# Performance work log

Measured on AMD Instinct MI355X. Metric: run time of the kernel, lower is better.

## Reference

```python
import jax
import jax.numpy as jnp
from jax import lax
import numpy as np

D_MODEL = 1024
BATCH = 8
SEQ = 4096
DEPTH = 2

A_HEADS = 4
A_DK = 64
A_DV = 64
B_HEADS = 8
B_GROUPS = 2
B_HPG = B_HEADS // B_GROUPS
B_DH = 64
C_HEADS = 4
C_DH = 64
MIX_WIDTH = A_HEADS * A_DV + B_HEADS * B_DH + C_HEADS * C_DH
D_FF = 4 * D_MODEL
ROPE_THETA = 500000.0
ROT_DIM = B_DH // 4
EPS = 1e-6
NEG_BIG = -1e30
POS_BIG = 1e30
TINY = 1e-30
HGRN_CHUNK = 64
CMP_BLOCK = 32
CMP_STRIDE = 16
CMP_HIDDEN = 128
SEL_BLOCK = 64
SEL_TOPK = 16
WINDOW = 512
NSA_QBLOCK = 64
FOX_QBLOCK = 128

IN_SPLIT = (
    A_HEADS * A_DK, A_HEADS * A_DK, A_HEADS * A_DV, A_HEADS * A_DV,
    B_HEADS * B_DH,
    B_GROUPS * B_DH, B_GROUPS * B_DH,
    B_GROUPS * B_DH, B_GROUPS * B_DH,
    B_GROUPS * B_DH, B_GROUPS * B_DH,
    3 * B_HEADS,
    C_HEADS * C_DH, C_HEADS * C_DH, C_HEADS * C_DH, C_HEADS,
)
IN_WIDTH = sum(IN_SPLIT)


def _rmsnorm(x, g):
    xf = x.astype(jnp.float32)
    var = jnp.mean(xf * xf, axis=-1, keepdims=True)
    return xf * lax.rsqrt(var + EPS) * g.astype(jnp.float32)


def _rope_partial(x, pos):
    half = ROT_DIM // 2
    inv_freq = jnp.power(jnp.float32(ROPE_THETA), -jnp.arange(0, ROT_DIM, 2, dtype=jnp.float32) / ROT_DIM)
    ang = pos.astype(jnp.float32)[:, None] * inv_freq[None, :]
    ang = ang.reshape((1, pos.shape[0]) + (1,) * (x.ndim - 3) + (half,))
    cos, sin = jnp.cos(ang), jnp.sin(ang)
    x1 = x[..., :half]
    x2 = x[..., half:ROT_DIM]
    return jnp.concatenate([x1 * cos - x2 * sin, x2 * cos + x1 * sin, x[..., ROT_DIM:]], axis=-1)


def _masked_softmax(logits, mask):
    logits = jnp.where(mask, logits.astype(jnp.float32), NEG_BIG)
    m = jnp.max(logits, axis=-1, keepdims=True)
    p = jnp.where(mask, jnp.exp(logits - m), 0.0)
    return p / jnp.maximum(jnp.sum(p, axis=-1, keepdims=True), TINY)


def _hgrn2(q, f_logit, i_val, g_out, lb, onorm_g):
    bsz, seq = q.shape[0], q.shape[1]
    lb = lb.reshape(A_HEADS, A_DK)
    z = f_logit.astype(jnp.float32).reshape(bsz, seq, A_HEADS, A_DK)
    f = lb + (1.0 - lb) * jax.nn.sigmoid(z)
    log_f = jnp.log(jnp.maximum(f, TINY))
    k = (1.0 - lb) * jax.nn.sigmoid(-z)
    qf = q.astype(jnp.float32).reshape(bsz, seq, A_HEADS, A_DK) * (A_DK ** -0.5)
    v = i_val.astype(jnp.float32).reshape(bsz, seq, A_HEADS, A_DV)
    n_chunks = seq // HGRN_CHUNK

    def to_chunks(t):
        return t.reshape(bsz, n_chunks, HGRN_CHUNK, A_HEADS, -1).transpose(1, 0, 3, 2, 4)

    causal = jnp.tril(jnp.ones((HGRN_CHUNK, HGRN_CHUNK), dtype=bool))

    def step(state, inp):
        qc, kc, vc, gc = inp
        G = jnp.cumsum(gc, axis=2)
        o_inter = jnp.einsum('bhtk,bhkv->bhtv', qc * jnp.exp(G), state)
        diff = G[:, :, :, None, :] - G[:, :, None, :, :]
        decay = jnp.exp(jnp.where(causal[:, :, None], diff, NEG_BIG))
        scores = jnp.einsum('bhtk,bhsk,bhtsk->bhts', qc, kc, decay)
        o_intra = jnp.einsum('bhts,bhsv->bhtv', scores, vc)
        g_last = G[:, :, -1:, :]
        k_dec = kc * jnp.exp(g_last - G)
        state = state * jnp.exp(g_last[:, :, 0, :])[..., None] + jnp.einsum('bhsk,bhsv->bhkv', k_dec, vc)
        return state, o_inter + o_intra

    state0 = jnp.zeros((bsz, A_HEADS, A_DK, A_DV), jnp.float32)
    _, o = lax.scan(step, state0, (to_chunks(qf), to_chunks(k), to_chunks(v), to_chunks(log_f)))
    o = o.transpose(1, 0, 3, 2, 4).reshape(bsz, seq, A_HEADS, A_DV)
    gate = jax.nn.silu(g_out.astype(jnp.float32)).reshape(bsz, seq, A_HEADS, A_DV)
    o = _rmsnorm(o, onorm_g) * gate
    return o.reshape(bsz, seq, A_HEADS * A_DV)


def _nsa(q, k_cmp, v_cmp, k_slc, v_slc, k_win, v_win, gates, qn_g, kn_g, cmp_pos, cmp_w1, cmp_w2):
    bsz, seq = q.shape[0], q.shape[1]
    pos = jnp.arange(seq)
    qh = _rope_partial(_rmsnorm(q.reshape(bsz, seq, B_GROUPS, B_HPG, B_DH), qn_g), pos) * (B_DH ** -0.5)
    ks = _rope_partial(_rmsnorm(k_slc.reshape(bsz, seq, B_GROUPS, B_DH), kn_g), pos)
    kw = _rope_partial(_rmsnorm(k_win.reshape(bsz, seq, B_GROUPS, B_DH), kn_g), pos)
    vs = v_slc.astype(jnp.float32).reshape(bsz, seq, B_GROUPS, B_DH)
    vw = v_win.astype(jnp.float32).reshape(bsz, seq, B_GROUPS, B_DH)

    n_sub = CMP_BLOCK // CMP_STRIDE
    n_cmp = seq // CMP_STRIDE - n_sub + 1

    def compress(t, which):
        sub = t.astype(jnp.float32).reshape(bsz, seq // CMP_STRIDE, CMP_STRIDE, B_GROUPS, B_DH)
        blocks = jnp.concatenate([sub[:, m:m + n_cmp] for m in range(n_sub)], axis=2)
        blocks = blocks + cmp_pos[which][None, None, :, None, :]
        flat = blocks.transpose(0, 1, 3, 2, 4).reshape(bsz, n_cmp, B_GROUPS, CMP_BLOCK * B_DH)
        hidden = jax.nn.gelu(flat @ cmp_w1[which])
        return hidden @ cmp_w2[which]

    cmp_end = jnp.arange(n_cmp) * CMP_STRIDE + CMP_BLOCK - 1
    kc = _rope_partial(_rmsnorm(compress(k_cmp.reshape(bsz, seq, B_GROUPS, B_DH), 0), kn_g), cmp_end)
    vc = compress(v_cmp.reshape(bsz, seq, B_GROUPS, B_DH), 1)

    n_sel = seq // SEL_BLOCK
    ci = np.arange(n_cmp)[:, None]
    sj = np.arange(n_sel)[None, :]
    c_start = ci * CMP_STRIDE
    overlap = jnp.asarray(((c_start <= sj * SEL_BLOCK + SEL_BLOCK - 1)
                           & (c_start + CMP_BLOCK - 1 >= sj * SEL_BLOCK)).astype(np.float32))
    topk = min(SEL_TOPK, n_sel)
    kb = ks.reshape(bsz, n_sel, SEL_BLOCK, B_GROUPS, B_DH).transpose(0, 3, 1, 2, 4)
    vb = vs.reshape(bsz, n_sel, SEL_BLOCK, B_GROUPS, B_DH).transpose(0, 3, 1, 2, 4)
    kw_pad = jnp.pad(kw, ((0, 0), (WINDOW, 0), (0, 0), (0, 0)))
    vw_pad = jnp.pad(vw, ((0, 0), (WINDOW, 0), (0, 0), (0, 0)))
    gate = jax.nn.sigmoid(gates.astype(jnp.float32)).reshape(bsz, seq, 3, B_GROUPS, B_HPG)
    b_idx = jnp.arange(bsz)[:, None, None, None]
    g_idx = jnp.arange(B_GROUPS)[None, :, None, None]
    sel_off = jnp.arange(SEL_BLOCK)
    win_off = jnp.arange(WINDOW + NSA_QBLOCK)
    blk_ids = jnp.arange(n_sel)

    def block_fn(blk):
        q0 = blk * NSA_QBLOCK
        t = q0 + jnp.arange(NSA_QBLOCK)
        qb = lax.dynamic_slice_in_dim(qh, q0, NSA_QBLOCK, axis=1)
        s_c = jnp.einsum('bqghd,bngd->bghqn', qb, kc)
        p_c = _masked_softmax(s_c, cmp_end[None, :] <= t[:, None])
        o_c = jnp.einsum('bghqn,bngd->bqghd', p_c, vc)
        imp = jnp.einsum('bghqn,nj->bgqj', p_c, overlap)
        cur = (t // SEL_BLOCK)[:, None]
        forced = (blk_ids[None, :] == 0) | (blk_ids[None, :] == cur) | (blk_ids[None, :] == cur - 1)
        imp = jnp.where(forced, POS_BIG, imp)
        imp = jnp.where(blk_ids[None, :] * SEL_BLOCK > t[:, None], NEG_BIG, imp)
        vals, idx = lax.top_k(imp, topk)
        k_sel = kb[b_idx, g_idx, idx]
        v_sel = vb[b_idx, g_idx, idx]
        s_s = jnp.einsum('bqghd,bgqkld->bghqkl', qb, k_sel).reshape(bsz, B_GROUPS, B_HPG, NSA_QBLOCK, topk * SEL_BLOCK)
        key_pos = idx[..., None] * SEL_BLOCK + sel_off
        m_s = (key_pos <= t[None, None, :, None, None]) & (vals > NEG_BIG * 0.5)[..., None]
        m_s = m_s.reshape(bsz, B_GROUPS, 1, NSA_QBLOCK, topk * SEL_BLOCK)
        p_s = _masked_softmax(s_s, m_s).reshape(bsz, B_GROUPS, B_HPG, NSA_QBLOCK, topk, SEL_BLOCK)
        o_s = jnp.einsum('bghqkl,bgqkld->bqghd', p_s, v_sel)
        kwb = lax.dynamic_slice_in_dim(kw_pad, q0, WINDOW + NSA_QBLOCK, axis=1)
        vwb = lax.dynamic_slice_in_dim(vw_pad, q0, WINDOW + NSA_QBLOCK, axis=1)
        kpos = q0 - WINDOW + win_off
        m_w = (kpos[None, :] >= 0) & (kpos[None, :] <= t[:, None]) & (kpos[None, :] > t[:, None] - WINDOW)
        s_w = jnp.einsum('bqghd,bkgd->bghqk', qb, kwb)
        p_w = _masked_softmax(s_w, m_w)
        o_w = jnp.einsum('bghqk,bkgd->bqghd', p_w, vwb)
        gb = lax.dynamic_slice_in_dim(gate, q0, NSA_QBLOCK, axis=1)
        return gb[:, :, 0, :, :, None] * o_c + gb[:, :, 1, :, :, None] * o_s + gb[:, :, 2, :, :, None] * o_w

    out = lax.map(block_fn, jnp.arange(seq // NSA_QBLOCK))
    return out.transpose(1, 0, 2, 3, 4, 5).reshape(bsz, seq, B_HEADS * B_DH)


def _fox(q, k, v, f_logit, qn_g, kn_g, fb):
    bsz, seq = q.shape[0], q.shape[1]
    qh = _rmsnorm(q.reshape(bsz, seq, C_HEADS, C_DH), qn_g) * (C_DH ** -0.5)
    kh = _rmsnorm(k.reshape(bsz, seq, C_HEADS, C_DH), kn_g)
    vh = v.astype(jnp.float32).reshape(bsz, seq, C_HEADS, C_DH)
    log_f = jax.nn.log_sigmoid(f_logit.astype(jnp.float32) + fb.astype(jnp.float32))
    c = jnp.cumsum(log_f, axis=1).transpose(0, 2, 1)
    kpos = jnp.arange(seq)

    def block_fn(blk):
        q0 = blk * FOX_QBLOCK
        t = q0 + jnp.arange(FOX_QBLOCK)
        qb = lax.dynamic_slice_in_dim(qh, q0, FOX_QBLOCK, axis=1)
        cq = lax.dynamic_slice_in_dim(c, q0, FOX_QBLOCK, axis=2)
        s = jnp.einsum('bqhd,bkhd->bhqk', qb, kh) + cq[..., None] - c[:, :, None, :]
        p = _masked_softmax(s, kpos[None, :] <= t[:, None])
        return jnp.einsum('bhqk,bkhd->bqhd', p, vh)

    out = lax.map(block_fn, jnp.arange(seq // FOX_QBLOCK))
    return out.transpose(1, 0, 2, 3, 4).reshape(bsz, seq, C_HEADS * C_DH)


def setup_inputs(seed: int = 0) -> dict:
    key = jax.random.key(seed)
    ks = jax.random.split(key, 17)

    def nrm(k, shape, scale):
        return jax.random.normal(k, shape, jnp.float32) * scale

    return {
        'x': nrm(ks[0], (BATCH, SEQ, D_MODEL), 1.0),
        'norm1_g': 1.0 + nrm(ks[1], (DEPTH, D_MODEL), 0.02),
        'w_in': nrm(ks[2], (DEPTH, D_MODEL, IN_WIDTH), D_MODEL ** -0.5),
        'hgrn_lb_logits': nrm(ks[3], (DEPTH, A_HEADS * A_DK), 0.1),
        'hgrn_onorm_g': 1.0 + nrm(ks[4], (DEPTH, A_DV), 0.02),
        'nsa_qn_g': 1.0 + nrm(ks[5], (DEPTH, B_DH), 0.02),
        'nsa_kn_g': 1.0 + nrm(ks[6], (DEPTH, B_DH), 0.02),
        'nsa_cmp_pos': nrm(ks[7], (DEPTH, 2, CMP_BLOCK, B_DH), 0.02),
        'nsa_cmp_w1': nrm(ks[8], (DEPTH, 2, CMP_BLOCK * B_DH, CMP_HIDDEN), (CMP_BLOCK * B_DH) ** -0.5),
# ... rest of the reference not shown
```

## Files before the change

### kernel.hip

```cpp
#include <hip/hip_runtime.h>
#include <hip/hip_cooperative_groups.h>
#include <stdint.h>
#include <cstdio>
namespace cg = cooperative_groups;

#ifndef MULTI_LAUNCH
#define MULTI_LAUNCH 0
#endif

typedef unsigned short bf16_t;
typedef short bf16x8 __attribute__((ext_vector_type(8)));
typedef float f32x4 __attribute__((ext_vector_type(4)));
typedef unsigned long long u64;
typedef __attribute__((address_space(3))) unsigned* ldsp_t;
typedef unsigned u32x16 __attribute__((ext_vector_type(16)));
#define DEVI __device__ __forceinline__

constexpr int T_TOK = 32768, SEQ = 4096, DM = 1024, DFF = 4096;
constexpr int PJ_LD = 3072;
constexpr int NW_IN = 3100, NW_IN_PAD = 3200;
constexpr int NPHASE = 15;

constexpr size_t OFF_WIN = 0;
constexpr size_t OFF_WO = OFF_WIN + (size_t)2 * NW_IN_PAD * 1024 * 2;
constexpr size_t OFF_WUP = OFF_WO + (size_t)2 * 1024 * 1024 * 2;
constexpr size_t OFF_WDN = OFF_WUP + (size_t)2 * 4096 * 1024 * 2;
constexpr size_t OFF_W1T = OFF_WDN + (size_t)2 * 4096 * 1024 * 2;
constexpr size_t OFF_W2T = OFF_W1T + (size_t)2 * 2 * 128 * 2048 * 2;
constexpr size_t OFF_CBIAS = OFF_W2T + (size_t)2 * 2 * 64 * 128 * 2;
constexpr size_t OFF_CTR = OFF_CBIAS + 2048;
constexpr size_t OFF_ROPE = OFF_CTR + 256;
constexpr size_t OFF_GATES = OFF_ROPE + (size_t)4096 * 16 * 4;
constexpr size_t OFF_FOXC = OFF_GATES + (size_t)T_TOK * 32 * 4;
constexpr size_t OFF_KC = OFF_FOXC + (size_t)8 * 4 * 4096 * 4;
constexpr size_t OFF_VCT = OFF_KC + (size_t)8 * 2 * 256 * 64 * 2;
constexpr size_t OFF_DECAY = OFF_VCT + (size_t)8 * 2 * 256 * 64 * 2;
constexpr size_t OFF_KVT = OFF_DECAY + (size_t)2048 * 64 * 4;
constexpr size_t OFF_ST = OFF_KVT + (size_t)2048 * 4096 * 4;
constexpr size_t OFF_ACT = OFF_ST + (size_t)2048 * 4096 * 2;
constexpr size_t OFF_BIG = OFF_ACT + (size_t)T_TOK * 1024 * 2;
constexpr size_t OFF_VT_IN_BIG = (size_t)T_TOK * PJ_LD * 2;
constexpr size_t OFF_ACT2 = OFF_BIG + (size_t)T_TOK * 4096 * 2;
constexpr size_t OFF_SSQ = OFF_ACT2 + (size_t)T_TOK * 1024 * 2;
constexpr size_t WS_NEED = OFF_SSQ + (size_t)T_TOK * 16 * 4;

constexpr int LDS_BYTES = 67584;

struct Params {
    const float *x, *norm1_g, *w_in, *lb_logits, *onorm_g, *nsa_qn_g, *nsa_kn_g, *cmp_pos, *cmp_w1, *cmp_w2,
        *fox_qn_g, *fox_kn_g, *fox_fb, *w_o, *norm2_g, *w_up, *w_down;
    float* out;
    char* ws;
};

DEVI unsigned pk2(float lo, float hi) { unsigned r; asm("v_cvt_pk_bf16_f32 %0, %1, %2" : "=v"(r) : "v"(lo), "v"(hi)); return r; }
DEVI bf16_t f2bf(float f) { return (bf16_t)(pk2(f, 0.f) & 0xffffu); }
DEVI float bf2f(bf16_t h) { return __uint_as_float(((unsigned)h) << 16); }
DEVI float bflo(unsigned u) { return __uint_as_float(u << 16); }
DEVI float bfhi(unsigned u) { return __uint_as_float(u & 0xffff0000u); }
DEVI f32x4 mfma(bf16x8 a, bf16x8 b, f32x4 c) { return __builtin_amdgcn_mfma_f32_16x16x32_bf16(a, b, c, 0, 0, 0); }
DEVI int otid() { int t; asm volatile("v_mov_b32 %0, %1" : "=v"(t) : "v"(threadIdx.x)); return t; }
DEVI float wave_sum(float v) {
#pragma unroll
    for (int o = 32; o >= 1; o >>= 1) v += __shfl_xor(v, o);
    return v;
}
DEVI bf16x8 mk8(unsigned a, unsigned b, unsigned c, unsigned d) {
    uint4 u = make_uint4(a, b, c, d);
    return *(bf16x8*)&u;
}
DEVI bf16x8 ld8(const bf16_t* p) { uint4 u = *(const uint4*)p; return *(bf16x8*)&u; }
DEVI bf16x8 ld4x2(const bf16_t* p0, const bf16_t* p1) {
    uint2 a = *(const uint2*)p0, b = *(const uint2*)p1;
    return mk8(a.x, a.y, b.x, b.y);
}

DEVI int win_colmap(int n) {
    if (n < 2304) return n;
    if (n < 3072) return n + 24;
    if (n < 3096) return n - 768;
    return n;
}
__device__ void transpose_tile(const float* __restrict__ src, int ld_src, bf16_t* __restrict__ dst, int ld_dst, int k0, int n0, int nvalid,
                               int colmode, float* tile) {
    const int tid = otid();
    for (int idx = tid; idx < 4096; idx += 256) {
        const int i = idx >> 6, j = idx & 63, n = n0 + j;
        float v = 0.f;
        if (n < nvalid) v = src[(size_t)(k0 + i) * ld_src + (colmode ? win_colmap(n) : n)];
        tile[i * 65 + j] = v;
    }
    __syncthreads();
    for (int idx = tid; idx < 4096; idx += 256) {
        const int j = idx >> 6, i = idx & 63;
        dst[(size_t)(n0 + j) * ld_dst + k0 + i] = f2bf(tile[i * 65 + j]);
    }
    __syncthreads();
}

__device__ void norm_phase(const float* __restrict__ xin, const float* __restrict__ g, bf16_t* __restrict__ hout) {
    const int tid = otid(); const int lane = tid & 63, w = tid >> 6;
    for (int row = blockIdx.x * 4 + w; row < T_TOK; row += gridDim.x * 4) {
        const float4* xr = (const float4*)(xin + (size_t)row * DM);
        float4 v[4]; float ss = 0.f;
#pragma unroll
        for (int i = 0; i < 4; ++i) { v[i] = xr[lane + 64 * i]; ss += v[i].x * v[i].x + v[i].y * v[i].y + v[i].z * v[i].z + v[i].w * v[i].w; }
        ss = wave_sum(ss);
        const float r = rsqrtf(ss * (1.0f / 1024.0f) + 1e-6f);
#pragma unroll
        for (int i = 0; i < 4; ++i) {
            const float4 gg = ((const float4*)g)[lane + 64 * i];
            uint2 o; o.x = pk2(v[i].x * r * gg.x, v[i].y * r * gg.y); o.y = pk2(v[i].z * r * gg.z, v[i].w * r * gg.w);
            *(uint2*)(hout + (size_t)row * DM + (lane + 64 * i) * 4) = o;
        }
    }
}

__device__ void prep_phase(const Params& p, char* lds) {
    float* tile = (float*)lds;
    if (blockIdx.x == 0 && otid() < 64) ((unsigned*)(p.ws + OFF_CTR))[otid()] = 0u;
    bf16_t* win_t = (bf16_t*)(p.ws + OFF_WIN); bf16_t* wo_t = (bf16_t*)(p.ws + OFF_WO);
    bf16_t* wup_t = (bf16_t*)(p.ws + OFF_WUP); bf16_t* wdn_t = (bf16_t*)(p.ws + OFF_WDN);
    bf16_t* w1t = (bf16_t*)(p.ws + OFF_W1T); bf16_t* w2t = (bf16_t*)(p.ws + OFF_W2T);
    const int J0 = 1600, J1 = J0 + 512, J2 = J1 + 2048, J3 = J2 + 2048, J4 = J3 + 256, J5 = J4 + 8, J6 = J5 + 128, J7 = J6 + 128;
    for (int job = blockIdx.x; job < J7; job += gridDim.x) {
        if (job < J0) { const int L = job / 800, r = job % 800, kt = r / 50, nt = r % 50;
            transpose_tile(p.w_in + (size_t)L * 1024 * NW_IN, NW_IN, win_t + (size_t)L * NW_IN_PAD * 1024, 1024, kt * 64, nt * 64, NW_IN, 1, tile);
        } else if (job < J1) { const int j = job - J0, L = j / 256, r = j % 256, kt = r / 16, nt = r % 16;
            transpose_tile(p.w_o + (size_t)L * 1024 * 1024, 1024, wo_t + (size_t)L * 1024 * 1024, 1024, kt * 64, nt * 64, 1024, 0, tile);
        } else if (job < J2) { const int j = job - J1, L = j / 1024, r = j % 1024, kt = r / 64, nt = r % 64;
            transpose_tile(p.w_up + (size_t)L * 1024 * 4096, 4096, wup_t + (size_t)L * 4096 * 1024, 1024, kt * 64, nt * 64, 4096, 0, tile);
        } else if (job < J3) { const int j = job - J2, L = j / 1024, r = j % 1024, kt = r / 16, nt = r % 16;
            transpose_tile(p.w_down + (size_t)L * 4096 * 1024, 1024, wdn_t + (size_t)L * 1024 * 4096, 4096, kt * 64, nt * 64, 1024, 0, tile);
        } else if (job < J4) { const int j = job - J3, lw = j / 64, r = j % 64, kt = r / 2, nt = r % 2;
            transpose_tile(p.cmp_w1 + (size_t)lw * 2048 * 128, 128, w1t + (size_t)lw * 128 * 2048, 2048, kt * 64, nt * 64, 128, 0, tile);
        } else if (job < J5) { const int j = job - J4, lw = j / 2, kt = j % 2;
            transpose_tile(p.cmp_w2 + (size_t)lw * 128 * 64, 64, w2t + (size_t)lw * 64 * 128, 128, kt * 64, 0, 64, 0, tile);
        } else if (job < J6) {
            const int t_ = otid(); const int o = (job - J5) * 4 + (t_ >> 6), lane = t_ & 63, lw = o >> 7, hid = o & 127;
            const float* pos = p.cmp_pos + (size_t)lw * 2048; const float* w1 = p.cmp_w1 + (size_t)lw * 2048 * 128 + hid;
            float s = 0.f;
            for (int k = lane; k < 2048; k += 64) s += pos[k] * w1[(size_t)k * 128];
            s = wave_sum(s);
            if (lane == 0) ((float*)(p.ws + OFF_CBIAS))[o] = s;
        } else {
            const int e = (job - J6) * 256 + otid(), pos = e >> 3, i = e & 7;
            const float invf[8] = {1.0f, 0.1939227432012558f, 0.03760603070259094f, 0.007292664609849453f, 0.0014142135623842478f,
                                   0.00027424818836152554f, 5.318296098266728e-05f, 1.0313386155758053e-05f};
            float fr = 1.0f;
#pragma unroll
            for (int q = 0; q < 8; ++q) if (i == q) fr = invf[q];
            const float ang = (float)pos * fr;
            const double a = (double)ang; const double n = rint(a * 0.15915494309189535); const float rr = (float)(a - n * 6.283185307179586);
            float* rt = (float*)(p.ws + OFF_ROPE);
            rt[pos * 16 + i] = __cosf(rr); rt[pos * 16 + 8 + i] = __sinf(rr);
        }
    }
    norm_phase(p.x, p.norm1_g, (bf16_t*)(p.ws + OFF_ACT));
}

enum { EPI_PROJ = 0, EPI_WO = 1, EPI_UP = 2, EPI_DOWN = 3 };

DEVI void proj_epilogue(const Params& p, int L, const f32x4 (&acc)[4][4], int m0w, int cc, int lane) {
    const int quad = lane >> 4, l15 = lane & 15;
    bf16_t* proj = (bf16_t*)(p.ws + OFF_BIG); bf16_t* VT = (bf16_t*)(p.ws + OFF_BIG + OFF_VT_IN_BIG);
    float* gates = (float*)(p.ws + OFF_GATES); const float* rope = (const float*)(p.ws + OFF_ROPE);
    if (cc > 48) return;
    int kind = 0, vidx = 0; const float* gain = nullptr; float scale = 1.f; bool dorope = false;
    if (cc >= 8 && cc < 12) { kind = 5; vidx = cc - 8; }
    else if (cc >= 16 && cc < 24) { kind = 1; gain = p.nsa_qn_g + L * 64; scale = 0.125f; dorope = true; }
    else if (cc == 28 || cc == 29 || cc == 32 || cc == 33) { kind = 1; gain = p.nsa_kn_g + L * 64; dorope = true; }
    else if (cc == 30 || cc == 31) { kind = 5; vidx = 4 + (cc - 30); }
    else if (cc == 34 || cc == 35) { kind = 5; vidx = 6 + (cc - 34); }
    else if (cc >= 36 && cc < 40) { kind = 1; gain = p.fox_qn_g + L * 64; scale = 0.125f; }
    else if (cc >= 40 && cc < 44) { kind = 1; gain = p.fox_kn_g + L * 64; }
    else if (cc >= 44 && cc < 48) { kind = 5; vidx = 8 + (cc - 44); }
    else if (cc == 48) kind = 6;
#pragma unroll
    for (int mi = 0; mi < 4; ++mi) {
        const int token = m0w + mi * 16 + l15, pos = token & 4095, bb = token >> 12;
        float v[4][4];
#pragma unroll
        for (int ni = 0; ni < 4; ++ni)
#pragma unroll
            for (int j = 0; j < 4; ++j) v[ni][j] = acc[mi][ni][j];
        if (kind == 6) {
#pragma unroll
            for (int ni = 0; ni < 2; ++ni)
#pragma unroll
                for (int j = 0; j < 4; ++j) { const int d = ni * 16 + quad * 4 + j;
                    if (d < 24) gates[(size_t)token * 32 + d] = 1.0f / (1.0f + __expf(-v[ni][j]));
                    else if (d < 28) gates[(size_t)token * 32 + d] = v[ni][j]; }
            continue;
        }
        if (kind == 1) {
            float ss = 0.f;
#pragma unroll
            for (int ni = 0; ni < 4; ++ni)
#pragma unroll
                for (int j = 0; j < 4; ++j) ss += v[ni][j] * v[ni][j];
            ss += __shfl_xor(ss, 16); ss += __shfl_xor(ss, 32);
            const float r = rsqrtf(ss * (1.0f / 64.0f) + 1e-6f);
#pragma unroll
            for (int ni = 0; ni < 4; ++ni) { const float4 gg = *(const float4*)(gain + ni * 16 + quad * 4);
                v[ni][0] *= r * gg.x; v[ni][1] *= r * gg.y; v[ni][2] *= r * gg.z; v[ni][3] *= r * gg.w; }
            if (dorope) {
                const float4 cs = *(const float4*)(rope + pos * 16 + (quad & 1) * 4), sn = *(const float4*)(rope + pos * 16 + 8 + (quad & 1) * 4);
                const float cv[4] = {cs.x, cs.y, cs.z, cs.w}, sv[4] = {sn.x, sn.y, sn.z, sn.w};
#pragma unroll
                for (int j = 0; j < 4; ++j) { const float xx = v[0][j], pp = __shfl_xor(xx, 32);
                    v[0][j] = (quad < 2) ? (xx * cv[j] - pp * sv[j]) : (xx * cv[j] + pp * sv[j]); }
            }
#pragma unroll
            for (int ni = 0; ni < 4; ++ni)
#pragma unroll
                for (int j = 0; j < 4; ++j) v[ni][j] *= scale;
        }
        if (kind == 5) {
#pragma unroll
            for (int ni = 0; ni < 4; ++ni)
#pragma unroll
                for (int j = 0; j < 4; ++j) { const int d = ni * 16 + quad * 4 + j;
                    VT[((size_t)(vidx * 8 + bb) * 64 + d) * 4096 + pos] = f2bf(v[ni][j]); }
        } else {
#pragma unroll
            for (int ni = 0; ni < 4; ++ni) { uint2 o; o.x = pk2(v[ni][0], v[ni][1]); o.y = pk2(v[ni][2], v[ni][3]);
                *(uint2*)(proj + (size_t)token * PJ_LD + cc * 64 + ni * 16 + quad * 4) = o; }
        }
    }
}

DEVI void g_load(uint4 (&RA)[4], uint4 (&RB)[4], const bf16_t* Ap, const bf16_t* Bp, int K, int KT) {
#pragma unroll
    for (int i = 0; i < 4; ++i) { RA[i] = *(const uint4*)(Ap + (size_t)(32 * i) * K + KT * 64); RB[i] = *(const uint4*)(Bp + (size_t)(32 * i) * K + KT * 64); }
}
DEVI void g_swrite(const uint4 (&RA)[4], const uint4 (&RB)[4], char* d_) {
#pragma unroll
    for (int i = 0; i < 4; ++i) { *(uint4*)(d_ + i * 4096) = RA[i]; *(uint4*)(d_ + 16384 + i * 4096) = RB[i]; }
}
DEVI void g_compute(const char* sA, f32x4 (&acc)[4][4], int wm, int wn, int quad, int l15) {
    const char* sB = sA + 16384;
#pragma unroll
    for (int ks = 0; ks < 2; ++ks) {
        bf16x8 af[4], bfr[4]; const int ch = ks * 4 + quad;
#pragma unroll
        for (int mi = 0; mi < 4; ++mi) { const int row = wm * 64 + mi * 16 + l15; af[mi] = *(const bf16x8*)(sA + row * 128 + ((ch ^ (row & 7)) << 4)); }
#pragma unroll
        for (int ni = 0; ni < 4; ++ni) { const int row = wn * 64 + ni * 16 + l15; bfr[ni] = *(const bf16x8*)(sB + row * 128 + ((ch ^ (row & 7)) << 4)); }
#pragma unroll
        for (int mi = 0; mi < 4; ++mi)
#pragma unroll
            for (int ni = 0; ni < 4; ++ni) acc[mi][ni] = mfma(bfr[ni], af[mi], acc[mi][ni]);
    }
}

DEVI float row_rstd(const float* ssq, int m) {
    const float4 a = *(const float4*)(ssq + (size_t)m * 16), b = *(const float4*)(ssq + (size_t)m * 16 + 4), c = *(const float4*)(ssq + (size_t)m * 16 + 8), d = *(const float4*)(ssq + (size_t)m * 16 + 12);
    const float t = ((a.x + a.y) + (a.z + a.w)) + ((b.x + b.y) + (b.z + b.w)) + ((c.x + c.y) + (c.z + c.w)) + ((d.x + d.y) + (d.z + d.w));
    return rsqrtf(t * (1.0f / 1024.0f) + 1e-6f);
}

template <int EPI>
__device__ void gemm_phase(const Params& p, int L, char* lds) {
    const bf16_t* A; const bf16_t* Bt; int K, nNt;
    if (EPI == EPI_PROJ) { A = (const bf16_t*)(p.ws + OFF_ACT); Bt = (const bf16_t*)(p.ws + OFF_WIN) + (size_t)L * NW_IN_PAD * 1024; K = 1024; nNt = 25; }
    else if (EPI == EPI_WO) { A = (const bf16_t*)(p.ws + OFF_ACT); Bt = (const bf16_t*)(p.ws + OFF_WO) + (size_t)L * 1024 * 1024; K = 1024; nNt = 8; }
    else if (EPI == EPI_UP) { A = (const bf16_t*)(p.ws + OFF_ACT2); Bt = (const bf16_t*)(p.ws + OFF_WUP) + (size_t)L * 4096 * 1024; K = 1024; nNt = 32; }
    else { A = (const bf16_t*)(p.ws + OFF_BIG); Bt = (const bf16_t*)(p.ws + OFF_WDN) + (size_t)L * 1024 * 4096; K = 4096; nNt = 8; }
    const int tid = otid(), lane = tid & 63, w = tid >> 6, quad = lane >> 4, l15 = lane & 15, wm = w >> 1, wn = w & 1;
    const int xcd = blockIdx.x & 7, loc = blockIdx.x >> 3, nloc = gridDim.x >> 3;
    const int nk = K / 64;
    for (int it = loc; it < 32 * nNt; it += nloc) {
        const int gsz = 8 * nNt, mloc = (it / gsz) * 8 + (it & 7), nloc_t = (it % gsz) >> 3;
        const int m0 = (xcd + 8 * mloc) * 128, n0 = nloc_t * 128;
        f32x4 acc[4][4];
#pragma unroll
        for (int a = 0; a < 4; ++a)
#pragma unroll
            for (int b = 0; b < 4; ++b) acc[a][b] = (f32x4){0.f, 0.f, 0.f, 0.f};
        u32x16 ra0, rb0, ra1, rb1;
        const int lrow = tid >> 3, lc = tid & 7;
        const bf16_t* Ap = A + (size_t)(m0 + lrow) * K + lc * 8;
        const bf16_t* Bp = Bt + (size_t)(n0 + lrow) * K + lc * 8;
        const int woff = lrow * 128 + ((lc ^ (lrow & 7)) << 4);
#define G_LD1(R, P, I, KT) { const uint4 t_ = *(const uint4*)((P) + (size_t)(32 * I) * K + (KT) * 64); R[4 * I] = t_.x; R[4 * I + 1] = t_.y; R[4 * I + 2] = t_.z; R[4 * I + 3] = t_.w; }
#define G_LOAD(RA, RB, KT) { G_LD1(RA, Ap, 0, KT) G_LD1(RB, Bp, 0, KT) G_LD1(RA, Ap, 1, KT) G_LD1(RB, Bp, 1, KT) G_LD1(RA, Ap, 2, KT) G_LD1(RB, Bp, 2, KT) G_LD1(RA, Ap, 3, KT) G_LD1(RB, Bp, 3, KT) }
#define G_SW1(R, D, I) *(uint4*)((D) + I * 4096) = make_uint4(R[4 * I], R[4 * I + 1], R[4 * I + 2], R[4 * I + 3]);
#define G_SWRITE(RA, RB, DST) { G_SW1(RA, DST, 0) G_SW1(RB, (DST) + 16384, 0) G_SW1(RA, DST, 1) G_SW1(RB, (DST) + 16384, 1) G_SW1(RA, DST, 2) G_SW1(RB, (DST) + 16384, 2) G_SW1(RA, DST, 3) G_SW1(RB, (DST) + 16384, 3) }
        G_LOAD(ra0, rb0, 0)
        G_LOAD(ra1, rb1, 1)
        G_SWRITE(ra0, rb0, lds + woff)
        __syncthreads();
#pragma unroll 1
        for (int kt = 0; kt < nk - 2; kt += 2) {
            G_LOAD(ra0, rb0, kt + 2)
            __builtin_amdgcn_sched_barrier(0);
            g_compute(lds, acc, wm, wn, quad, l15);
            G_SWRITE(ra1, rb1, lds + 32768 + woff)
            __syncthreads();
            G_LOAD(ra1, rb1, kt + 3)
            __builtin_amdgcn_sched_barrier(0);
            g_compute(lds + 32768, acc, wm, wn, quad, l15);
            G_SWRITE(ra0, rb0, lds + woff)
            __syncthreads();
        }
        g_compute(lds, acc, wm, wn, quad, l15);
        G_SWRITE(ra1, rb1, lds + 32768 + woff)
        __syncthreads();
        g_compute(lds + 32768, acc, wm, wn, quad, l15);
        __syncthreads();
#undef G_LOAD
#undef G_SWRITE
#undef G_LD1
#undef G_SW1
        if (EPI == EPI_PROJ) {
            if (L > 0) {
#pragma unroll
                for (int mi = 0; mi < 4; ++mi) { const float r = row_rstd((const float*)(p.ws + OFF_SSQ), m0 + wm * 64 + mi * 16 + l15);
#pragma unroll
                    for (int ni = 0; ni < 4; ++ni) acc[mi][ni] = acc[mi][ni] * r; }
            }
            proj_epilogue(p, L, acc, m0 + wm * 64, (n0 + wn * 64) >> 6, lane);
        } else if (EPI == EPI_UP) {
            bf16_t* hid = (bf16_t*)(p.ws + OFF_BIG);
#pragma unroll
            for (int mi = 0; mi < 4; ++mi) { const float r = row_rstd((const float*)(p.ws + OFF_SSQ), m0 + wm * 64 + mi * 16 + l15);
#pragma unroll
                for (int ni = 0; ni < 4; ++ni) { const int m = m0 + wm * 64 + mi * 16 + l15, n = n0 + wn * 64 + ni * 16 + quad * 4;
                    float a0 = fmaxf(acc[mi][ni][0] * r, 0.f), a1 = fmaxf(acc[mi][ni][1] * r, 0.f), a2 = fmaxf(acc[mi][ni][2] * r, 0.f), a3 = fmaxf(acc[mi][ni][3] * r, 0.f);
                    uint2 o; o.x = pk2(a0 * a0, a1 * a1); o.y = pk2(a2 * a2, a3 * a3);
                    *(uint2*)(hid + (size_t)m * DFF + n) = o; } }
        } else {
            const float* xin = (EPI == EPI_WO && L == 0) ? p.x : p.out;
            const bool emit = (EPI == EPI_WO) || (L + 1 < 2);
            const float* gn = (EPI == EPI_WO) ? (p.norm2_g + L * 1024) : (p.norm1_g + (L + 1 < 2 ? L + 1 : L) * 1024);
            bf16_t* hn = (bf16_t*)(p.ws + ((EPI == EPI_WO) ? OFF_ACT2 : OFF_ACT));
            float* ssq = (float*)(p.ws + OFF_SSQ);
#pragma unroll
            for (int mi = 0; mi < 4; ++mi) {
                const int m = m0 + wm * 64 + mi * 16 + l15; float ss = 0.f;
#pragma unroll
                for (int ni = 0; ni < 4; ++ni) { const int n = n0 + wn * 64 + ni * 16 + quad * 4;
                    float4 xv = *(const float4*)(xin + (size_t)m * DM + n);
                    xv.x += acc[mi][ni][0]; xv.y += acc[mi][ni][1]; xv.z += acc[mi][ni][2]; xv.w += acc[mi][ni][3];
                    *(float4*)(p.out + (size_t)m * DM + n) = xv;
                    if (emit) { const float4 gg = *(const float4*)(gn + n);
                        uint2 o; o.x = pk2(xv.x * gg.x, xv.y * gg.y); o.y = pk2(xv.z * gg.z, xv.w * gg.w);
                        *(uint2*)(hn + (size_t)m * DM + n) = o;
                        ss += (xv.x * xv.x + xv.y * xv.y) + (xv.z * xv.z + xv.w * xv.w); } }
                if (emit) { ss += __shfl_xor(ss, 16); ss += __shfl_xor(ss, 32);
                    if (quad == 0) ssq[(size_t)m * 16 + (n0 >> 7) * 2 + wn] = ss; }
            }
        }
    }
}

DEVI float hgrn_lb(const Params& p, int L, int hk) {
    if (L == 0) return 0.f;
    const float l0 = p.lb_logits[hk], l1 = p.lb_logits[256 + hk];
    return 1.0f / (1.0f + __expf(l0 - l1));
}

__device__ void hgrn_a_unit(const Params& p, int L, int u, char* lds) {
    const int tid = otid(), lane = tid & 63, w = tid >> 6, quad = lane >> 4, l15 = lane & 15;
    const int c = u & 63, h = (u >> 6) & 3, b = u >> 8;
    const bf16_t* proj = (const bf16_t*)(p.ws + OFF_BIG); const bf16_t* VT = (const bf16_t*)(p.ws + OFF_BIG + OFF_VT_IN_BIG);
    float* segtot = (float*)lds;
    bf16_t* KDt = (bf16_t*)(lds + 1024);
    const int k = tid & 63, seg = tid >> 6;
    const float lb = hgrn_lb(p, L, h * 64 + k);
    float gl[16], kkv[16]; float run = 0.f;
    const bf16_t* zp = proj + (size_t)(b * 4096 + c * 64 + seg * 16) * PJ_LD + 256 + h * 64 + k;
#pragma unroll
    for (int i = 0; i < 16; ++i) {
        const float z = bf2f(zp[(size_t)i * PJ_LD]);
        const float sg = 1.0f / (1.0f + __expf(-z)), sn = 1.0f / (1.0f + __expf(z));
        const float f = lb + (1.0f - lb) * sg;
        run += __logf(fmaxf(f, 1e-30f)); gl[i] = run; kkv[i] = (1.0f - lb) * sn;
    }
    segtot[seg * 64 + k] = run;
    __syncthreads();
    float off = 0.f, tot = 0.f;
#pragma unroll
    for (int s = 0; s < 4; ++s) { const float t = segtot[s * 64 + k]; tot += t; if (s < seg) off += t; }
    unsigned pkd[8];
#pragma unroll
    for (int i = 0; i < 8; ++i) {
        const float a0 = kkv[2 * i] * __expf(tot - (off + gl[2 * i])), a1 = kkv[2 * i + 1] * __expf(tot - (off + gl[2 * i + 1]));
        pkd[i] = pk2(a0, a1);
    }
    *(uint4*)(KDt + k * 72 + seg * 16) = make_uint4(pkd[0], pkd[1], pkd[2], pkd[3]);
    *(uint4*)(KDt + k * 72 + seg * 16 + 8) = make_uint4(pkd[4], pkd[5], pkd[6], pkd[7]);
    if (seg == 0) ((float*)(p.ws + OFF_DECAY))[u * 64 + k] = __expf(tot);
    __syncthreads();
    const bf16_t* vt = VT + ((size_t)(h * 8 + b) * 64) * 4096 + c * 64;
    float* kvt = (float*)(p.ws + OFF_KVT) + (size_t)u * 4096;
    bf16x8 af[2];
#pragma unroll
    for (int ks = 0; ks < 2; ++ks) af[ks] = ld8(vt + (size_t)(w * 16 + l15) * 4096 + ks * 32 + quad * 8);
#pragma unroll
    for (int kt = 0; kt < 4; ++kt) {
        f32x4 acc = (f32x4){0.f, 0.f, 0.f, 0.f};
#pragma unroll
        for (int ks = 0; ks < 2; ++ks) { const bf16x8 bfr = *(const bf16x8*)(KDt + (kt * 16 + l15) * 72 + ks * 32 + quad * 8); acc = mfma(af[ks], bfr, acc); }
#pragma unroll
        for (int j = 0; j < 4; ++j) kvt[(w * 16 + quad * 4 + j) * 64 + kt * 16 + l15] = acc[j];
    }
    __syncthreads();
}

__device__ void hgrn_scan_phase(const Params& p) {
    const float* kvt = (const float*)(p.ws + OFF_KVT); const float* dec = (const float*)(p.ws + OFF_DECAY);
    bf16_t* st = (bf16_t*)(p.ws + OFF_ST);
    for (int e = blockIdx.x * 256 + otid(); e < 32 * 4096; e += gridDim.x * 256) {
        const int bh = e >> 12, vk = e & 4095, k = vk & 63;
        float S = 0.f;
#pragma unroll 8
        for (int c = 0; c < 64; ++c) {
            const int u = bh * 64 + c;
            st[(size_t)u * 4096 + vk] = f2bf(S);
            S = S * dec[u * 64 + k] + kvt[(size_t)u * 4096 + vk];
        }
    }
}

__device__ void hgrn_c_unit(const Params& p, int L, int u, char* lds) {
    const int tid = otid(), lane = tid & 63, w = tid >> 6, quad = lane >> 4, l15 = lane & 15;
    const int c = u & 63, h = (u >> 6) & 3, b = u >> 8;
    const bf16_t* proj = (const bf16_t*)(p.ws + OFF_BIG); const bf16_t* VT = (const bf16_t*)(p.ws + OFF_BIG + OFF_VT_IN_BIG);
    float* Gs = (float*)lds; float* KKs = Gs + 64 * 65; float* Qs = KKs + 64 * 65; float* segtot = Qs + 64 * 65;
    {
        const int k = tid & 63, seg = tid >> 6;
        const float lb = hgrn_lb(p, L, h * 64 + k);
        float gl[16], kkv[16]; float run = 0.f;
        const bf16_t* zp = proj + (size_t)(b * 4096 + c * 64 + seg * 16) * PJ_LD + 256 + h * 64 + k;
#pragma unroll
        for (int i = 0; i < 16; ++i) {
            const float z = bf2f(zp[(size_t)i * PJ_LD]);
            const float sg = 1.0f / (1.0f + __expf(-z)), sn = 1.0f / (1.0f + __expf(z));
            const float f = lb + (1.0f - lb) * sg;
            run += __logf(fmaxf(f, 1e-30f)); gl[i] = run; kkv[i] = (1.0f - lb) * sn;
            Qs[(seg * 16 + i) * 65 + k] = bf2f(zp[(size_t)i * PJ_LD - 256]) * 0.125f;
        }
        segtot[seg * 64 + k] = run;
        __syncthreads();
        float off = 0.f;
#pragma unroll
        for (int s = 0; s < 4; ++s) { const float t = segtot[s * 64 + k]; if (s < seg) off += t; }
#pragma unroll
        for (int i = 0; i < 16; ++i) { Gs[(seg * 16 + i) * 65 + k] = off + gl[i]; KKs[(seg * 16 + i) * 65 + k] = kkv[i]; }
        __syncthreads();
    }
    const int I = w;
    const int tq = 16 * I + l15;
    bf16x8 qt[2], qg[2];
#pragma unroll
    for (int ks = 0; ks < 2; ++ks) {
        float a[8], g8[8];
#pragma unroll
        for (int j = 0; j < 8; ++j) {
            const int k = ks * 32 + quad * 8 + j;
            const float G = Gs[tq * 65 + k], q = Qs[tq * 65 + k];
            const float gref = (I == 0) ? 0.f : Gs[(16 * I - 1) * 65 + k];
            a[j] = q * __expf(G - gref); g8[j] = q * __expf(G);
        }
        qt[ks] = mk8(pk2(a[0], a[1]), pk2(a[2], a[3]), pk2(a[4], a[5]), pk2(a[6], a[7]));
        qg[ks] = mk8(pk2(g8[0], g8[1]), pk2(g8[2], g8[3]), pk2(g8[4], g8[5]), pk2(g8[6], g8[7]));
    }
    f32x4 O[4];
#pragma unroll
    for (int vt = 0; vt < 4; ++vt) O[vt] = (f32x4){0.f, 0.f, 0.f, 0.f};
    const bf16_t* st = (const bf16_t*)(p.ws + OFF_ST) + (size_t)u * 4096;
#pragma unroll
    for (int vt = 0; vt < 4; ++vt)
#pragma unroll
        for (int ks = 0; ks < 2; ++ks) O[vt] = mfma(ld8(st + (vt * 16 + l15) * 64 + ks * 32 + quad * 8), qg[ks], O[vt]);
    const bf16_t* vtp = VT + ((size_t)(h * 8 + b) * 64) * 4096 + c * 64;
    for (int Jp = 0; Jp <= (I >> 1); ++Jp) {
        f32x4 sc[2];
#pragma unroll
        for (int jj = 0; jj < 2; ++jj) {
            const int J = 2 * Jp + jj;
            sc[jj] = (f32x4){0.f, 0.f, 0.f, 0.f};
            if (J <= I) {
                const int s = 16 * J + l15;
#pragma unroll
                for (int ks = 0; ks < 2; ++ks) {
                    float a[8];
#pragma unroll
                    for (int j = 0; j < 8; ++j) {
                        const int k = ks * 32 + quad * 8 + j;
                        const float gref = (I == 0) ? 0.f : Gs[(16 * I - 1) * 65 + k];
                        a[j] = KKs[s * 65 + k] * __expf(gref - Gs[s * 65 + k]);
                    }
                    sc[jj] = mfma(mk8(pk2(a[0], a[1]), pk2(a[2], a[3]), pk2(a[4], a[5]), pk2(a[6], a[7])), qt[ks], sc[jj]);
                }
#pragma unroll
                for (int j = 0; j < 4; ++j) { const int s2 = 16 * J + quad * 4 + j; if (s2 > tq) sc[jj][j] = 0.f; }
            }
        }
        const bf16x8 P = mk8(pk2(sc[0][0], sc[0][1]), pk2(sc[0][2], sc[0][3]), pk2(sc[1][0], sc[1][1]), pk2(sc[1][2], sc[1][3]));
#pragma unroll
        for (int vt = 0; vt < 4; ++vt) {
            const bf16_t* r = vtp + (size_t)(vt * 16 + l15) * 4096 + 32 * Jp + quad * 4;
// ... 492 lines not shown
```

Baseline: 5.362 ms.

## Widen GEMM tiles to 128x256 with BK=32 and new LDS swizzle

Restructures the shared GEMM phase so each block computes a 128x256 output tile (each wave 64x128, 32 accumulator fragments) with a K-step of 32 instead of a 128x128 tile with K-step 64. The LDS layout, swizzle, load and store macros, the padded W_in width (3200 to 3328) and the transpose job counts are all changed to match. Epilogues are reworked to handle the wider per-wave tile, and the RMS row scale moves into the projection epilogue. The aim is more MFMA work per LDS fragment load and fewer tiles. In exchange the kernel needs twice the accumulator registers, which may lower occupancy, does twice as many K iterations each with its own barrier, and wastes more work on the padded projection columns.

```diff
diff --git a/kernel.hip b/kernel.hip
--- a/kernel.hip
+++ b/kernel.hip
@@ -14,11 +14,12 @@
 typedef unsigned long long u64;
 typedef __attribute__((address_space(3))) unsigned* ldsp_t;
 typedef unsigned u32x16 __attribute__((ext_vector_type(16)));
+typedef unsigned u32x8 __attribute__((ext_vector_type(8)));
 #define DEVI __device__ __forceinline__
 
 constexpr int T_TOK = 32768, SEQ = 4096, DM = 1024, DFF = 4096;
 constexpr int PJ_LD = 3072;
-constexpr int NW_IN = 3100, NW_IN_PAD = 3200;
+constexpr int NW_IN = 3100, NW_IN_PAD = 3328;
 constexpr int NPHASE = 15;
 
 constexpr size_t OFF_WIN = 0;
@@ -122,9 +123,9 @@
     bf16_t* win_t = (bf16_t*)(p.ws + OFF_WIN); bf16_t* wo_t = (bf16_t*)(p.ws + OFF_WO);
     bf16_t* wup_t = (bf16_t*)(p.ws + OFF_WUP); bf16_t* wdn_t = (bf16_t*)(p.ws + OFF_WDN);
     bf16_t* w1t = (bf16_t*)(p.ws + OFF_W1T); bf16_t* w2t = (bf16_t*)(p.ws + OFF_W2T);
-    const int J0 = 1600, J1 = J0 + 512, J2 = J1 + 2048, J3 = J2 + 2048, J4 = J3 + 256, J5 = J4 + 8, J6 = J5 + 128, J7 = J6 + 128;
+    const int J0 = 1664, J1 = J0 + 512, J2 = J1 + 2048, J3 = J2 + 2048, J4 = J3 + 256, J5 = J4 + 8, J6 = J5 + 128, J7 = J6 + 128;
     for (int job = blockIdx.x; job < J7; job += gridDim.x) {
-        if (job < J0) { const int L = job / 800, r = job % 800, kt = r / 50, nt = r % 50;
+        if (job < J0) { const int L = job / 832, r = job % 832, kt = r / 52, nt = r % 52;
             transpose_tile(p.w_in + (size_t)L * 1024 * NW_IN, NW_IN, win_t + (size_t)L * NW_IN_PAD * 1024, 1024, kt * 64, nt * 64, NW_IN, 1, tile);
         } else if (job < J1) { const int j = job - J0, L = j / 256, r = j % 256, kt = r / 16, nt = r % 16;
             transpose_tile(p.w_o + (size_t)L * 1024 * 1024, 1024, wo_t + (size_t)L * 1024 * 1024, 1024, kt * 64, nt * 64, 1024, 0, tile);
@@ -161,7 +162,14 @@
 
 enum { EPI_PROJ = 0, EPI_WO = 1, EPI_UP = 2, EPI_DOWN = 3 };
 
-DEVI void proj_epilogue(const Params& p, int L, const f32x4 (&acc)[4][4], int m0w, int cc, int lane) {
+DEVI float row_rstd(const float* ssq, int m) {
+    const float4 a = *(const float4*)(ssq + (size_t)m * 16), b = *(const float4*)(ssq + (size_t)m * 16 + 4), c = *(const float4*)(ssq + (size_t)m * 16 + 8), d = *(const float4*)(ssq + (size_t)m * 16 + 12);
+    const float t = ((a.x + a.y) + (a.z + a.w)) + ((b.x + b.y) + (b.z + b.w)) + ((c.x + c.y) + (c.z + c.w)) + ((d.x + d.y) + (d.z + d.w));
+    return rsqrtf(t * (1.0f / 1024.0f) + 1e-6f);
+}
+
+template <int CH>
+DEVI void proj_epilogue(const Params& p, int L, const f32x4 (&acc)[4][8], int m0w, int cc, int lane) {
     const int quad = lane >> 4, l15 = lane & 15;
     bf16_t* proj = (bf16_t*)(p.ws + OFF_BIG); bf16_t* VT = (bf16_t*)(p.ws + OFF_BIG + OFF_VT_IN_BIG);
     float* gates = (float*)(p.ws + OFF_GATES); const float* rope = (const float*)(p.ws + OFF_ROPE);
@@ -179,11 +187,12 @@
 #pragma unroll
     for (int mi = 0; mi < 4; ++mi) {
         const int token = m0w + mi * 16 + l15, pos = token & 4095, bb = token >> 12;
+        const float rs = (L > 0) ? row_rstd((const float*)(p.ws + OFF_SSQ), token) : 1.0f;
         float v[4][4];
 #pragma unroll
         for (int ni = 0; ni < 4; ++ni)
 #pragma unroll
-            for (int j = 0; j < 4; ++j) v[ni][j] = acc[mi][ni][j];
+            for (int j = 0; j < 4; ++j) v[ni][j] = acc[mi][CH * 4 + ni][j] * rs;
         if (kind == 6) {
 #pragma unroll
             for (int ni = 0; ni < 2; ++ni)
@@ -191,6 +200,7 @@
                 for (int j = 0; j < 4; ++j) { const int d = ni * 16 + quad * 4 + j;
                     if (d < 24) gates[(size_t)token * 32 + d] = 1.0f / (1.0f + __expf(-v[ni][j]));
                     else if (d < 28) gates[(size_t)token * 32 + d] = v[ni][j]; }
+            asm volatile("" ::: "memory");
             continue;
         }
         if (kind == 1) {
@@ -227,6 +237,7 @@
             for (int ni = 0; ni < 4; ++ni) { uint2 o; o.x = pk2(v[ni][0], v[ni][1]); o.y = pk2(v[ni][2], v[ni][3]);
                 *(uint2*)(proj + (size_t)token * PJ_LD + cc * 64 + ni * 16 + quad * 4) = o; }
         }
+        asm volatile("" ::: "memory");
     }
 }
 
@@ -254,39 +265,42 @@
     }
 }
 
-DEVI float row_rstd(const float* ssq, int m) {
-    const float4 a = *(const float4*)(ssq + (size_t)m * 16), b = *(const float4*)(ssq + (size_t)m * 16 + 4), c = *(const float4*)(ssq + (size_t)m * 16 + 8), d = *(const float4*)(ssq + (size_t)m * 16 + 12);
-    const float t = ((a.x + a.y) + (a.z + a.w)) + ((b.x + b.y) + (b.z + b.w)) + ((c.x + c.y) + (c.z + c.w)) + ((d.x + d.y) + (d.z + d.w));
-    return rsqrtf(t * (1.0f / 1024.0f) + 1e-6f);
-}
-
 template <int EPI>
-__device__ void gemm_phase(const Params& p, int L, char* lds) {
+__device__ __forceinline__ void gemm_phase(const Params& p, int L, char* lds) {
     const bf16_t* A; const bf16_t* Bt; int K, nNt;
-    if (EPI == EPI_PROJ) { A = (const bf16_t*)(p.ws + OFF_ACT); Bt = (const bf16_t*)(p.ws + OFF_WIN) + (size_t)L * NW_IN_PAD * 1024; K = 1024; nNt = 25; }
-    else if (EPI == EPI_WO) { A = (const bf16_t*)(p.ws + OFF_ACT); Bt = (const bf16_t*)(p.ws + OFF_WO) + (size_t)L * 1024 * 1024; K = 1024; nNt = 8; }
-    else if (EPI == EPI_UP) { A = (const bf16_t*)(p.ws + OFF_ACT2); Bt = (const bf16_t*)(p.ws + OFF_WUP) + (size_t)L * 4096 * 1024; K = 1024; nNt = 32; }
-    else { A = (const bf16_t*)(p.ws + OFF_BIG); Bt = (const bf16_t*)(p.ws + OFF_WDN) + (size_t)L * 1024 * 4096; K = 4096; nNt = 8; }
+    if (EPI == EPI_PROJ) { A = (const bf16_t*)(p.ws + OFF_ACT); Bt = (const bf16_t*)(p.ws + OFF_WIN) + (size_t)L * NW_IN_PAD * 1024; K = 1024; nNt = NW_IN_PAD / 256; }
+    else if (EPI == EPI_WO) { A = (const bf16_t*)(p.ws + OFF_ACT); Bt = (const bf16_t*)(p.ws + OFF_WO) + (size_t)L * 1024 * 1024; K = 1024; nNt = 4; }
+    else if (EPI == EPI_UP) { A = (const bf16_t*)(p.ws + OFF_ACT2); Bt = (const bf16_t*)(p.ws + OFF_WUP) + (size_t)L * 4096 * 1024; K = 1024; nNt = 16; }
+    else { A = (const bf16_t*)(p.ws + OFF_BIG); Bt = (const bf16_t*)(p.ws + OFF_WDN) + (size_t)L * 1024 * 4096; K = 4096; nNt = 4; }
     const int tid = otid(), lane = tid & 63, w = tid >> 6, quad = lane >> 4, l15 = lane & 15, wm = w >> 1, wn = w & 1;
     const int xcd = blockIdx.x & 7, loc = blockIdx.x >> 3, nloc = gridDim.x >> 3;
-    const int nk = K / 64;
+    const int nk = K / 32;
+    const int gsw = (0x1230 >> (((l15 >> 2) & 3) * 4)) & 3;
+    const int rsw = (quad ^ gsw) << 4;
     for (int it = loc; it < 32 * nNt; it += nloc) {
+        const int tl = otid();
+        const int lrow = tl >> 2, lc = tl & 3;
+        const int woff = lrow * 64 + ((lc ^ ((0x1230 >> (((lrow >> 2) & 3) * 4)) & 3)) << 4);
         const int gsz = 8 * nNt, mloc = (it / gsz) * 8 + (it & 7), nloc_t = (it % gsz) >> 3;
-        const int m0 = (xcd + 8 * mloc) * 128, n0 = nloc_t * 128;
-        f32x4 acc[4][4];
+        const int m0 = (xcd + 8 * mloc) * 128, n0 = nloc_t * 256;
+        f32x4 acc[4][8];
 #pragma unroll
         for (int a = 0; a < 4; ++a)
 #pragma unroll
-            for (int b = 0; b < 4; ++b) acc[a][b] = (f32x4){0.f, 0.f, 0.f, 0.f};
-        u32x16 ra0, rb0, ra1, rb1;
-        const int lrow = tid >> 3, lc = tid & 7;
+            for (int b = 0; b < 8; ++b) acc[a][b] = (f32x4){0.f, 0.f, 0.f, 0.f};
+        u32x8 ra0, ra1; u32x16 rb0, rb1;
         const bf16_t* Ap = A + (size_t)(m0 + lrow) * K + lc * 8;
         const bf16_t* Bp = Bt + (size_t)(n0 + lrow) * K + lc * 8;
-        const int woff = lrow * 128 + ((lc ^ (lrow & 7)) << 4);
-#define G_LD1(R, P, I, KT) { const uint4 t_ = *(const uint4*)((P) + (size_t)(32 * I) * K + (KT) * 64); R[4 * I] = t_.x; R[4 * I + 1] = t_.y; R[4 * I + 2] = t_.z; R[4 * I + 3] = t_.w; }
-#define G_LOAD(RA, RB, KT) { G_LD1(RA, Ap, 0, KT) G_LD1(RB, Bp, 0, KT) G_LD1(RA, Ap, 1, KT) G_LD1(RB, Bp, 1, KT) G_LD1(RA, Ap, 2, KT) G_LD1(RB, Bp, 2, KT) G_LD1(RA, Ap, 3, KT) G_LD1(RB, Bp, 3, KT) }
+#define G_LD1(R, P, I, KT) { const uint4 t_ = *(const uint4*)((P) + (size_t)(64 * I) * K + (KT) * 32); R[4 * I] = t_.x; R[4 * I + 1] = t_.y; R[4 * I + 2] = t_.z; R[4 * I + 3] = t_.w; }
+#define G_LOAD(RA, RB, KT) { G_LD1(RA, Ap, 0, KT) G_LD1(RB, Bp, 0, KT) G_LD1(RA, Ap, 1, KT) G_LD1(RB, Bp, 1, KT) G_LD1(RB, Bp, 2, KT) G_LD1(RB, Bp, 3, KT) }
 #define G_SW1(R, D, I) *(uint4*)((D) + I * 4096) = make_uint4(R[4 * I], R[4 * I + 1], R[4 * I + 2], R[4 * I + 3]);
-#define G_SWRITE(RA, RB, DST) { G_SW1(RA, DST, 0) G_SW1(RB, (DST) + 16384, 0) G_SW1(RA, DST, 1) G_SW1(RB, (DST) + 16384, 1) G_SW1(RA, DST, 2) G_SW1(RB, (DST) + 16384, 2) G_SW1(RA, DST, 3) G_SW1(RB, (DST) + 16384, 3) }
+#define G_SWRITE(RA, RB, DST) { G_SW1(RA, DST, 0) G_SW1(RB, (DST) + 8192, 0) G_SW1(RA, DST, 1) G_SW1(RB, (DST) + 8192, 1) G_SW1(RB, (DST) + 8192, 2) G_SW1(RB, (DST) + 8192, 3) }
+#define G_COMPUTE(BUF) { const char* sA_ = (BUF) + (wm * 64 + l15) * 64 + rsw; const char* sB_ = (BUF) + 8192 + (wn * 128 + l15) * 64 + rsw; \
+            bf16x8 af[4]; \
+            _Pragma("unroll") for (int i_ = 0; i_ < 4; ++i_) af[i_] = *(const bf16x8*)(sA_ + i_ * 1024); \
+            _Pragma("unroll") for (int nh = 0; nh < 2; ++nh) { bf16x8 bfr[4]; \
+                _Pragma("unroll") for (int i_ = 0; i_ < 4; ++i_) bfr[i_] = *(const bf16x8*)(sB_ + (nh * 4 + i_) * 1024); \
+                _Pragma("unroll") for (int mi = 0; mi < 4; ++mi) _Pragma("unroll") for (int ni = 0; ni < 4; ++ni) acc[mi][nh * 4 + ni] = mfma(bfr[ni], af[mi], acc[mi][nh * 4 + ni]); } }
         G_LOAD(ra0, rb0, 0)
         G_LOAD(ra1, rb1, 1)
         G_SWRITE(ra0, rb0, lds + woff)
@@ -295,38 +309,36 @@
         for (int kt = 0; kt < nk - 2; kt += 2) {
             G_LOAD(ra0, rb0, kt + 2)
             __builtin_amdgcn_sched_barrier(0);
-            g_compute(lds, acc, wm, wn, quad, l15);
-            G_SWRITE(ra1, rb1, lds + 32768 + woff)
+            G_COMPUTE(lds)
+            G_SWRITE(ra1, rb1, lds + 24576 + woff)
             __syncthreads();
             G_LOAD(ra1, rb1, kt + 3)
             __builtin_amdgcn_sched_barrier(0);
-            g_compute(lds + 32768, acc, wm, wn, quad, l15);
+            G_COMPUTE(lds + 24576)
             G_SWRITE(ra0, rb0, lds + woff)
             __syncthreads();
         }
-        g_compute(lds, acc, wm, wn, quad, l15);
-        G_SWRITE(ra1, rb1, lds + 32768 + woff)
+        G_COMPUTE(lds)
+        G_SWRITE(ra1, rb1, lds + 24576 + woff)
         __syncthreads();
-        g_compute(lds + 32768, acc, wm, wn, quad, l15);
+        G_COMPUTE(lds + 24576)
         __syncthreads();
 #undef G_LOAD
 #undef G_SWRITE
 #undef G_LD1
 #undef G_SW1
+#undef G_COMPUTE
+        const int te = otid(); const int lane_e = te & 63, quad_e = lane_e >> 4, l15_e = lane_e & 15;
+        const int mw = m0 + ((te >> 7) & 1) * 64, nw = n0 + ((te >> 6) & 1) * 128;
         if (EPI == EPI_PROJ) {
-            if (L > 0) {
-#pragma unroll
-                for (int mi = 0; mi < 4; ++mi) { const float r = row_rstd((const float*)(p.ws + OFF_SSQ), m0 + wm * 64 + mi * 16 + l15);
-#pragma unroll
-                    for (int ni = 0; ni < 4; ++ni) acc[mi][ni] = acc[mi][ni] * r; }
-            }
-            proj_epilogue(p, L, acc, m0 + wm * 64, (n0 + wn * 64) >> 6, lane);
+            proj_epilogue<0>(p, L, acc, mw, (nw >> 6), lane_e);
+            proj_epilogue<1>(p, L, acc, mw, (nw >> 6) + 1, lane_e);
         } else if (EPI == EPI_UP) {
             bf16_t* hid = (bf16_t*)(p.ws + OFF_BIG);
 #pragma unroll
-            for (int mi = 0; mi < 4; ++mi) { const float r = row_rstd((const float*)(p.ws + OFF_SSQ), m0 + wm * 64 + mi * 16 + l15);
-#pragma unroll
-                for (int ni = 0; ni < 4; ++ni) { const int m = m0 + wm * 64 + mi * 16 + l15, n = n0 + wn * 64 + ni * 16 + quad * 4;
+            for (int mi = 0; mi < 4; ++mi) { const int m = mw + mi * 16 + l15_e; const float r = row_rstd((const float*)(p.ws + OFF_SSQ), m);
+#pragma unroll
+                for (int ni = 0; ni < 8; ++ni) { const int n = nw + ni * 16 + quad_e * 4;
                     float a0 = fmaxf(acc[mi][ni][0] * r, 0.f), a1 = fmaxf(acc[mi][ni][1] * r, 0.f), a2 = fmaxf(acc[mi][ni][2] * r, 0.f), a3 = fmaxf(acc[mi][ni][3] * r, 0.f);
                     uint2 o; o.x = pk2(a0 * a0, a1 * a1); o.y = pk2(a2 * a2, a3 * a3);
                     *(uint2*)(hid + (size_t)m * DFF + n) = o; } }
@@ -338,18 +350,24 @@
             float* ssq = (float*)(p.ws + OFF_SSQ);
 #pragma unroll
             for (int mi = 0; mi < 4; ++mi) {
-                const int m = m0 + wm * 64 + mi * 16 + l15; float ss = 0.f;
-#pragma unroll
-                for (int ni = 0; ni < 4; ++ni) { const int n = n0 + wn * 64 + ni * 16 + quad * 4;
-                    float4 xv = *(const float4*)(xin + (size_t)m * DM + n);
-                    xv.x += acc[mi][ni][0]; xv.y += acc[mi][ni][1]; xv.z += acc[mi][ni][2]; xv.w += acc[mi][ni][3];
-                    *(float4*)(p.out + (size_t)m * DM + n) = xv;
-                    if (emit) { const float4 gg = *(const float4*)(gn + n);
-                        uint2 o; o.x = pk2(xv.x * gg.x, xv.y * gg.y); o.y = pk2(xv.z * gg.z, xv.w * gg.w);
-                        *(uint2*)(hn + (size_t)m * DM + n) = o;
-                        ss += (xv.x * xv.x + xv.y * xv.y) + (xv.z * xv.z + xv.w * xv.w); } }
-                if (emit) { ss += __shfl_xor(ss, 16); ss += __shfl_xor(ss, 32);
-                    if (quad == 0) ssq[(size_t)m * 16 + (n0 >> 7) * 2 + wn] = ss; }
+#pragma unroll
+                for (int hf = 0; hf < 2; ++hf) {
+                    const int t3 = otid(); const int l15_e = t3 & 15, quad_e = (t3 >> 4) & 3;
+                    const int m = mw + mi * 16 + l15_e;
+                    float ss = 0.f;
+#pragma unroll
+                    for (int n4 = 0; n4 < 4; ++n4) { const int ni = hf * 4 + n4; const int n = nw + ni * 16 + quad_e * 4;
+                        float4 xv = *(const float4*)(xin + (size_t)m * DM + n);
+                        xv.x += acc[mi][ni][0]; xv.y += acc[mi][ni][1]; xv.z += acc[mi][ni][2]; xv.w += acc[mi][ni][3];
+                        *(float4*)(p.out + (size_t)m * DM + n) = xv;
+                        if (emit) { const float4 gg = *(const float4*)(gn + n);
+                            uint2 o; o.x = pk2(xv.x * gg.x, xv.y * gg.y); o.y = pk2(xv.z * gg.z, xv.w * gg.w);
+                            *(uint2*)(hn + (size_t)m * DM + n) = o;
+                            ss += (xv.x * xv.x + xv.y * xv.y) + (xv.z * xv.z + xv.w * xv.w); } }
+                    if (emit) { ss += __shfl_xor(ss, 16); ss += __shfl_xor(ss, 32);
+                        if (quad_e == 0) ssq[(size_t)m * 16 + ((nw >> 6) + hf)] = ss; }
+                    asm volatile("" ::: "memory");
+                }
             }
         }
     }
```

After: 5.129 ms. 1.05x faster.
